# Optimization experiments

Measured on AMD Instinct MI355X. Metric: run time of the kernel, lower is better.

## Reference

```python
"""Hybrid chunk-causal streaming-encoder layer with Hymba-style parallel head groups.

Per layer i:
  x += 1/2 * SwiGLU(RMSNorm(x))                                  (macaron half-FFN #1)
  h = RMSNorm(x);  [u | q | k | v] = h @ w_in                    (one combined input projection)
  y_ssm = GLU(S5(u))                                             (diagonal complex SSM head group)
  y_sb  = StickBreakingAttention(QKNorm(q), QKNorm(k), v)        (stick-breaking head group)
  x += concat(RMSNorm(y_ssm), RMSNorm(y_sb)) @ w_out             (one output projection)
  x += 1/2 * SwiGLU(RMSNorm(x))                                  (macaron half-FFN #2)
  x += RMSNorm((p[i] @ w_ple_proj) * sigmoid(RMSNorm(x) @ w_ple_gate))   (per-layer embedding)
Inputs: x (BATCH, SEQ, D_MODEL) f32, p (DEPTH, BATCH, SEQ, PLE_DIM) f32, parameters stacked over DEPTH.
Output: (BATCH, SEQ, D_MODEL).
"""
import math
import jax
import jax.numpy as jnp
from jax import lax

D_MODEL = 2048
BATCH = 8
SEQ = 4096
DEPTH = 1

CHUNK = 64
PLE_DIM = 256
MIX_WIDTH = D_MODEL
SSM_WIDTH = MIX_WIDTH // 2
SSM_GROUP = 16
SSM_GROUPS = SSM_WIDTH // SSM_GROUP
SSM_STATE = 64
SB_WIDTH = MIX_WIDTH - SSM_WIDTH
SB_HEAD_DIM = 128
SB_HEADS = SB_WIDTH // SB_HEAD_DIM
Q_BLOCK = 128
D_FF = ((8 * D_MODEL // 3 + 255) // 256) * 256
EPS = 1e-6
DT_MIN = 1e-3
DT_MAX = 1e-1
LAMBDA_RE_MAX = -1e-4


def rms_norm(x, gain):
    xf = x.astype(jnp.float32)
    y = xf * lax.rsqrt(jnp.mean(xf * xf, axis=-1, keepdims=True) + EPS)
    return (y * gain.astype(jnp.float32)).astype(x.dtype)


def swiglu(h, w_gate, w_up, w_down):
    return (jax.nn.silu(h @ w_gate) * (h @ w_up)) @ w_down


def _ssm_combine(left, right):
    a_l, b_l = left
    a_r, b_r = right
    return a_l * a_r, a_r * b_l + b_r


def s5_mixer(u, lam_re, lam_im, b_re, b_im, c_re, c_im, log_dt, d_skip, w_glu, b_glu):
    """u: (B, L, SSM_WIDTH) -> (B, L, SSM_WIDTH). Groups of 16 channels share one 64-dim complex diagonal state."""
    bsz, seq, _ = u.shape
    f32 = jnp.float32
    lam = lax.complex(jnp.minimum(lam_re.astype(f32), LAMBDA_RE_MAX), lam_im.astype(f32))
    dt = jnp.exp(log_dt.astype(f32))[:, None]
    lam_bar = jnp.exp(lam * dt)
    b_bar = ((lam_bar - 1.0) / lam)[:, :, None] * lax.complex(b_re.astype(f32), b_im.astype(f32))
    c = lax.complex(c_re.astype(f32), c_im.astype(f32))
    d = d_skip.astype(f32).reshape(SSM_GROUPS, SSM_GROUP)
    n_chunks = seq // CHUNK
    u_c = u.astype(f32).reshape(bsz, n_chunks, CHUNK, SSM_GROUPS, SSM_GROUP).transpose(1, 0, 2, 3, 4)
    a_chunk = jnp.broadcast_to(lam_bar, (bsz, CHUNK, SSM_GROUPS, SSM_STATE))

    def step(state, u_k):
        bu = jnp.einsum("bcgh,gph->bcgp", u_k, b_bar)
        a_cum, s_in = lax.associative_scan(_ssm_combine, (a_chunk, bu), axis=1)
        s = s_in + a_cum * state[:, None]
        y = jnp.real(jnp.einsum("bcgp,ghp->bcgh", s, c)) + d * u_k
        return s[:, -1], y

    state0 = jnp.zeros((bsz, SSM_GROUPS, SSM_STATE), jnp.complex64)
    _, y = lax.scan(step, state0, u_c)
    y = y.transpose(1, 0, 2, 3, 4).reshape(bsz, seq, SSM_WIDTH)
    z = jax.nn.gelu(y)
    out = z * jax.nn.sigmoid(z @ w_glu.astype(f32) + b_glu.astype(f32))
    return out.astype(u.dtype)


def stick_breaking_attention(q, k, v):
    """q, k, v: (B, H, L, Dh) -> (B, H, L, Dh). Strictly causal stick-breaking weights, no softmax, no positions."""
    f32 = jnp.float32
    seq = q.shape[2]
    scale = SB_HEAD_DIM ** -0.5
    qf, kf, vf = q.astype(f32), k.astype(f32), v.astype(f32)
    outs = []
    for blk in range(seq // Q_BLOCK):
        q0 = blk * Q_BLOCK
        k_end = q0 + Q_BLOCK
        z = jnp.einsum("bhqd,bhkd->bhqk", qf[:, :, q0:k_end], kf[:, :, :k_end]) * scale
        q_pos = q0 + jnp.arange(Q_BLOCK)[:, None]
        k_pos = jnp.arange(k_end)[None, :]
        before = k_pos < q_pos
        log_keep = jnp.where(before, jax.nn.log_sigmoid(-z), 0.0)
        log_pass = lax.cumsum(log_keep, axis=3, reverse=True) - log_keep
        w = jnp.where(before, jnp.exp(jax.nn.log_sigmoid(z) + log_pass), 0.0)
        outs.append(jnp.einsum("bhqk,bhkd->bhqd", w, vf[:, :, :k_end]))
    return jnp.concatenate(outs, axis=2).astype(q.dtype)


def setup_inputs(seed: int = 0) -> dict:
    key = jax.random.key(seed)
    ks = iter(jax.random.split(key, 40))
    D, F = D_MODEL, D_FF
    G, H, P = SSM_GROUPS, SSM_GROUP, SSM_STATE

    def nrm(shape, scale):
        return scale * jax.random.normal(next(ks), shape, jnp.float32)

    def gain(n):
        return 1.0 + nrm((DEPTH, n), 0.02)

    n_idx = jnp.arange(P, dtype=jnp.float32)
    return {
        "x": nrm((BATCH, SEQ, D), 1.0),
        "p": nrm((DEPTH, BATCH, SEQ, PLE_DIM), 1.0),
        "ffn1_norm": gain(D),
        "ffn1_w_gate": nrm((DEPTH, D, F), D ** -0.5),
        "ffn1_w_up": nrm((DEPTH, D, F), D ** -0.5),
        "ffn1_w_down": nrm((DEPTH, F, D), F ** -0.5),
        "mix_norm": gain(D),
        "w_in": nrm((DEPTH, D, SSM_WIDTH + 3 * SB_WIDTH), D ** -0.5),
        "ssm_lambda_re": -0.5 + nrm((DEPTH, G, P), 0.01),
        "ssm_lambda_im": math.pi * jnp.broadcast_to(n_idx, (DEPTH, G, P)) + nrm((DEPTH, G, P), 0.01),
        "ssm_b_re": nrm((DEPTH, G, P, H), (2 * H) ** -0.5),
        "ssm_b_im": nrm((DEPTH, G, P, H), (2 * H) ** -0.5),
        "ssm_c_re": nrm((DEPTH, G, H, P), (2 * P) ** -0.5),
        "ssm_c_im": nrm((DEPTH, G, H, P), (2 * P) ** -0.5),
        "ssm_log_dt": jax.random.uniform(next(ks), (DEPTH, G), jnp.float32, math.log(DT_MIN), math.log(DT_MAX)),
        "ssm_d": nrm((DEPTH, SSM_WIDTH), 1.0),
        "ssm_w_glu": nrm((DEPTH, SSM_WIDTH, SSM_WIDTH), SSM_WIDTH ** -0.5),
        "ssm_b_glu": nrm((DEPTH, SSM_WIDTH), 0.01),
        "q_norm": gain(SB_HEAD_DIM),
        "k_norm": gain(SB_HEAD_DIM),
        "out_norm_ssm": gain(SSM_WIDTH),
        "out_norm_sb": gain(SB_WIDTH),
        "w_out": nrm((DEPTH, MIX_WIDTH, D), MIX_WIDTH ** -0.5),
        "ffn2_norm": gain(D),
        "ffn2_w_gate": nrm((DEPTH, D, F), D ** -0.5),
        "ffn2_w_up": nrm((DEPTH, D, F), D ** -0.5),
        "ffn2_w_down": nrm((DEPTH, F, D), F ** -0.5),
        "ple_norm": gain(D),
        "w_ple_gate": nrm((DEPTH, D, D), D ** -0.5),
        "w_ple_proj": nrm((DEPTH, PLE_DIM, D), PLE_DIM ** -0.5),
        "ple_post_norm": gain(D),
    }


def reference(x, p, ffn1_norm, ffn1_w_gate, ffn1_w_up, ffn1_w_down, mix_norm, w_in,
              ssm_lambda_re, ssm_lambda_im, ssm_b_re, ssm_b_im, ssm_c_re, ssm_c_im,
              ssm_log_dt, ssm_d, ssm_w_glu, ssm_b_glu, q_norm, k_norm,
              out_norm_ssm, out_norm_sb, w_out, ffn2_norm, ffn2_w_gate, ffn2_w_up,
              ffn2_w_down, ple_norm, w_ple_gate, w_ple_proj, ple_post_norm):
    bsz, seq, _ = x.shape
    for i in range(DEPTH):
        x = x + 0.5 * swiglu(rms_norm(x, ffn1_norm[i]), ffn1_w_gate[i], ffn1_w_up[i], ffn1_w_down[i])

        h = rms_norm(x, mix_norm[i])
        proj = h @ w_in[i]
        u = proj[..., :SSM_WIDTH]
        q = proj[..., SSM_WIDTH:SSM_WIDTH + SB_WIDTH].reshape(bsz, seq, SB_HEADS, SB_HEAD_DIM)
        k = proj[..., SSM_WIDTH + SB_WIDTH:SSM_WIDTH + 2 * SB_WIDTH].reshape(bsz, seq, SB_HEADS, SB_HEAD_DIM)
        v = proj[..., SSM_WIDTH + 2 * SB_WIDTH:].reshape(bsz, seq, SB_HEADS, SB_HEAD_DIM)

        y_ssm = s5_mixer(u, ssm_lambda_re[i], ssm_lambda_im[i], ssm_b_re[i], ssm_b_im[i],
                         ssm_c_re[i], ssm_c_im[i], ssm_log_dt[i], ssm_d[i], ssm_w_glu[i], ssm_b_glu[i])

        q = rms_norm(q, q_norm[i]).transpose(0, 2, 1, 3)
        k = rms_norm(k, k_norm[i]).transpose(0, 2, 1, 3)
        y_sb = stick_breaking_attention(q, k, v.transpose(0, 2, 1, 3))
        y_sb = y_sb.transpose(0, 2, 1, 3).reshape(bsz, seq, SB_WIDTH)

        mixed = jnp.concatenate([rms_norm(y_ssm, out_norm_ssm[i]), rms_norm(y_sb, out_norm_sb[i])], axis=-1)
        x = x + mixed @ w_out[i]

        x = x + 0.5 * swiglu(rms_norm(x, ffn2_norm[i]), ffn2_w_gate[i], ffn2_w_up[i], ffn2_w_down[i])

        gate = jax.nn.sigmoid(rms_norm(x, ple_norm[i]) @ w_ple_gate[i])
        e = (p[i] @ w_ple_proj[i]) * gate
        x = x + rms_norm(e, ple_post_norm[i])
    return x
```

## Files before the change

### kernel.hip

```cpp
#include <hip/hip_runtime.h>
#include <hip/hip_cooperative_groups.h>
#include <cstdio>
#include <cstdint>
namespace cg = cooperative_groups;
namespace pg8 {
#define PG8_LAS __attribute__((address_space(3)))
typedef unsigned short bf16_t;
typedef short bf16x8 __attribute__((ext_vector_type(8)));
typedef float f32x4 __attribute__((ext_vector_type(4)));
typedef unsigned u32x4 __attribute__((ext_vector_type(4)));
constexpr int BM = 256, BK = 64, HALF = 128, HTB = HALF * BK * 2  , STAGE_BYTES = 8 * HTB, NXCD = 8, WGM = 8;

__host__ __device__ __forceinline__ int lds_byte(int r, int c) { const int st = (r >> 4) * 2 + (c >> 5), rr = r & 15, cc = c & 31, ob = rr * 64 + cc * 2; return st * 1024 + (ob ^ (((ob >> 9) & 1) << 5)); }
__host__ __device__ __forceinline__ void stage_rc(int b, int& R, int& C) { const int st = b / 1024, sb = b % 1024, swz = sb ^ (((sb >> 9) & 1) << 5); R = (st >> 1) * 16 + swz / 64; C = (st & 1) * 32 + (swz % 64) / 2; }
__host__ __device__ __forceinline__ int perm32(int rho) { const int n = rho >> 4, i = rho & 15; return 8 * (i >> 2) + 4 * n + (i & 3); }

struct Unit { int pm, pn, kh, par; };
struct Gemm { const bf16_t* A; const bf16_t* Bt; int M, N, K, KU; };

struct StaticOrder {
    int nM, nN, nwg, G, c;
    __host__ __device__ void init(int M, int N, int G_, int c_) { nM = M / BM; nN = N / BM; nwg = nM * nN; G = G_; c = c_; }
    __host__ __device__ bool next(int i, Unit& u) const {
        const long L = (long)i * G + c; if (L >= nwg) return false;
        int wgid = (int)L; { const int q = nwg / NXCD, r = nwg % NXCD, xcd = wgid % NXCD, off = wgid / NXCD; wgid = (xcd < r ? xcd * (q + 1) : r * (q + 1) + (xcd - r) * q) + off; }
        const int nig = WGM * nN, gid = wgid / nig, fm = gid * WGM, gsz = (nM - fm) < WGM ? (nM - fm) : WGM;
        u.pm = fm + ((wgid % nig) % gsz); u.pn = (wgid % nig) / gsz; u.kh = 0; return true;
    }
    __device__ __forceinline__ void a_ready(const Unit&) const {}
    __device__ __forceinline__ void done(const Unit&) const {}
};

__device__ __forceinline__ unsigned cvt_pk_bf16(float lo, float hi) { unsigned r; asm volatile("v_cvt_pk_bf16_f32 %0, %1, %2" : "=v"(r) : "v"(lo), "v"(hi)); return r; }
struct SplitOrder {
    StaticOrder base;
    __device__ bool next(int i, Unit& u) const { const bool r = base.next(i >> 1, u); u.kh = i & 1; return r; }
    __device__ __forceinline__ void a_ready(const Unit&) const {}
    __device__ __forceinline__ void done(const Unit&) const {}
};
typedef float f32x2 __attribute__((ext_vector_type(2)));
__device__ __forceinline__ float rstd_of(float ss, float inv_n) { return __builtin_amdgcn_rsqf(ss * inv_n + 1e-6f); }
__device__ __forceinline__ float sigmoid_f(float v) { return __builtin_amdgcn_rcpf(1.0f + __builtin_amdgcn_exp2f(-1.4426950408889634f * v)); }
__device__ __forceinline__ float bf_lo(unsigned w) { return __uint_as_float(w << 16); }
__device__ __forceinline__ float bf_hi(unsigned w) { return __uint_as_float(w & 0xffff0000u); }
__device__ __forceinline__ u32x4 pack8(const f32x4 a, const f32x4 b) { u32x4 w; w.x = cvt_pk_bf16(a[0], a[1]); w.y = cvt_pk_bf16(a[2], a[3]); w.z = cvt_pk_bf16(b[0], b[1]); w.w = cvt_pk_bf16(b[2], b[3]); return w; }
__device__ __forceinline__ float sumsq4(const f32x4 a) { return (a[0] * a[0] + a[1] * a[1]) + (a[2] * a[2] + a[3] * a[3]); }

struct EpiSwiGLU {
    static constexpr bool PERM = true, AFTER_DRAIN = false, MID = false, PREF = true;
    bf16_t* O; const float* ss; int ldo; PG8_LAS float* sl;
    __device__ __forceinline__ void prefetch(const Unit& u, int wid, int lane) const {
        if (wid < 4) __builtin_amdgcn_global_load_lds((const unsigned*)(ss + u.pm * BM + 64 * wid + lane), (PG8_LAS unsigned*)(sl + u.par * 256 + 64 * wid), 4, 0, 0);
    }
    __device__ __forceinline__ void operator()(f32x4 (&acc)[2][2][4][2], const Unit& u, int wr, int wc, int fr, int fq) const {
        const int row0 = u.pm * BM + wr * 64 + fr, col0 = u.pn * HALF + wc * 32 + 8 * fq;
#pragma unroll
        for (int ai = 0; ai < 2; ++ai)
#pragma unroll
            for (int m = 0; m < 4; ++m) {
                const int row = row0 + ai * HALF + m * 16; const float r = rstd_of(sl[u.par * 256 + ai * HALF + wr * 64 + m * 16 + fr], 1.0f / 2048.0f);
                f32x4 o[2];
#pragma unroll
                for (int n = 0; n < 2; ++n) { const f32x4 g = acc[ai][0][m][n] * r, uu = acc[ai][1][m][n] * r;
#pragma unroll
                    for (int e = 0; e < 4; ++e) o[n][e] = g[e] * uu[e] * sigmoid_f(g[e]); }
                *(u32x4*)(O + (((size_t)u.pm * (ldo / 64) + (col0 >> 6)) * BM + (ai * HALF + wr * 64 + m * 16 + fr)) * 64 + (col0 & 63)) = pack8(o[0], o[1]);
            }
    }
    __device__ __forceinline__ void mid(f32x4 (&)[2][2][4][2], const Unit&, int, int) const {}
};

template <int MODE, bool XF32> struct EpiResid {
    static constexpr bool PERM = true, AFTER_DRAIN = false, MID = (MODE == 1), PREF = false;
    const float* xin; bf16_t* xb; float* ssout; const float* ssa; const float* ssb;
    __device__ __forceinline__ void mid(f32x4 (&acc)[2][2][4][2], const Unit& u, int wr, int fr) const {
        {
            const int row0 = u.pm * BM + wr * 64 + fr;
#pragma unroll
            for (int ai = 0; ai < 2; ++ai)
#pragma unroll
                for (int m = 0; m < 4; ++m) { const int row = row0 + ai * HALF + m * 16;
                    const float ra = rstd_of(ssa[row], 1.0f / 1024.0f), rb = rstd_of(ssb[row], 1.0f / 1024.0f), ratio = ra * __builtin_amdgcn_rcpf(rb);
#pragma unroll
                    for (int bj = 0; bj < 2; ++bj)
#pragma unroll
                        for (int n = 0; n < 2; ++n) acc[ai][bj][m][n] = acc[ai][bj][m][n] * ratio;
                    asm volatile("" ::: "memory"); }
        }
    }
    __device__ __forceinline__ void operator()(f32x4 (&acc)[2][2][4][2], const Unit& u, int wr, int wc, int fr, int fq) const {
        if (MODE == 1 && u.kh == 0) { mid(acc, u, wr, fr); return; }
        const int row0 = u.pm * BM + wr * 64 + fr, col0 = u.pn * BM + wc * 32 + 8 * fq;
        u32x4 xw[2][4][2]; f32x4 xf[XF32 ? 16 : 1][2];
#pragma unroll
        for (int ai = 0; ai < 2; ++ai)
#pragma unroll
            for (int m = 0; m < 4; ++m)
#pragma unroll
                for (int bj = 0; bj < 2; ++bj) { const size_t off = (size_t)(row0 + ai * HALF + m * 16) * 2048 + col0 + bj * HALF;
                    if constexpr (XF32) { xf[(ai * 4 + m) * 2 + bj][0] = *(const f32x4*)(xin + off); xf[(ai * 4 + m) * 2 + bj][1] = *(const f32x4*)(xin + off + 4); }
                    else xw[ai][m][bj] = *(const u32x4*)(xb + off); }
#pragma unroll
        for (int ai = 0; ai < 2; ++ai)
#pragma unroll
            for (int m = 0; m < 4; ++m) {
                const int row = row0 + ai * HALF + m * 16; const size_t off = (size_t)row * 2048 + col0;
                float sc = 0.5f; if constexpr (MODE == 1) sc = rstd_of(ssb[row], 1.0f / 1024.0f);
                float q = 0.f;
#pragma unroll
                for (int bj = 0; bj < 2; ++bj) {
                    f32x4 x0, x1;
                    if constexpr (XF32) { x0 = xf[(ai * 4 + m) * 2 + bj][0]; x1 = xf[(ai * 4 + m) * 2 + bj][1]; }
                    else { const u32x4 w = xw[ai][m][bj]; x0 = (f32x4){bf_lo(w.x), bf_hi(w.x), bf_lo(w.y), bf_hi(w.y)}; x1 = (f32x4){bf_lo(w.z), bf_hi(w.z), bf_lo(w.w), bf_hi(w.w)}; }
                    const f32x4 v0 = x0 + acc[ai][bj][m][0] * sc, v1 = x1 + acc[ai][bj][m][1] * sc;
                    *(u32x4*)(xb + off + bj * HALF) = pack8(v0, v1);
                    q += sumsq4(v0) + sumsq4(v1);
                }
                q += __shfl_xor(q, 16); q += __shfl_xor(q, 32);
                if (fq == 0 && ssout) atomicAdd(ssout + row, q);
            }
    }
};

struct EpiWin {
    static constexpr bool PERM = true, AFTER_DRAIN = false, MID = false, PREF = false;
    const float* ss; bf16_t *UG, *Q, *K, *V; const float *gq, *gk; PG8_LAS float* xch;
    __device__ __forceinline__ void mid(f32x4 (&)[2][2][4][2], const Unit&, int, int) const {}
    __device__ __forceinline__ void operator()(f32x4 (&acc)[2][2][4][2], const Unit& u, int wr, int wc, int fr, int fq) const {
        const int row0 = u.pm * BM + wr * 64 + fr, seg = u.pn >> 2, lc0 = (u.pn & 3) * BM + wc * 32 + 8 * fq; const float* ssr = ss + row0;
        if (seg == 0) {
#pragma unroll
            for (int ai = 0; ai < 2; ++ai)
#pragma unroll
                for (int m = 0; m < 4; ++m) { const float r = rstd_of(ssr[ai * HALF + m * 16], 1.0f / 2048.0f); const int row = row0 + ai * HALF + m * 16, b = row >> 12, t = row & 4095;
// ... 98 lines not shown

struct EpiPlain {
    static constexpr bool PERM = true, AFTER_DRAIN = false, MID = false, PREF = false;
    bf16_t* O; int ldo;
    __device__ __forceinline__ void mid(f32x4 (&)[2][2][4][2], const Unit&, int, int) const {}
    __device__ __forceinline__ void operator()(f32x4 (&acc)[2][2][4][2], const Unit& u, int wr, int wc, int fr, int fq) const {
        const int row0 = u.pm * BM + wr * 64 + fr, col0 = u.pn * BM + wc * 32 + 8 * fq;
#pragma unroll
        for (int ai = 0; ai < 2; ++ai)
#pragma unroll
            for (int m = 0; m < 4; ++m) { const int row = row0 + ai * HALF + m * 16;
#pragma unroll
                for (int bj = 0; bj < 2; ++bj) *(u32x4*)(O + (size_t)row * ldo + col0 + bj * HALF) = pack8(acc[ai][bj][m][0], acc[ai][bj][m][1]); }
    }
};
template <class Epi, class Sched, bool ALIGN_EPI = false, bool SP2 = false, bool ABLK = false>
__device__ __forceinline__ void gemm_phase(PG8_LAS unsigned char* lds, const Gemm g, const Sched& S, const Epi& E, const int wave_s) {
    unsigned ones_ = ~0u; asm volatile("" : "+s"(ones_));
    const int lane = (int)__builtin_amdgcn_mbcnt_hi(ones_, __builtin_amdgcn_mbcnt_lo(ones_, 0u)), wid = wave_s, tid = wid * 64 + lane, wr = wid >> 2, wc = wid & 3, fr = lane & 15, fq = lane >> 4;
    const int K = g.K, nt = g.KU / BK;
    unsigned voffA[2], voffB[2];
#pragma unroll
    for (int i = 0; i < 2; ++i) { int R, C; stage_rc(tid * 16 + i * 8192, R, C); const int Rb = Epi::PERM ? ((R & ~31) + perm32(R & 31)) : R;
        voffA[i] = ABLK ? (unsigned)(R * BK + C) * 2u : (unsigned)(R * K + C) * 2u; voffB[i] = (unsigned)(Rb * K + C) * 2u; }
    const size_t kstep = (size_t)(BK * 2);
    const size_t hstep = (size_t)HALF * K * 2;
    const size_t tstep = 2 * hstep;
    const size_t kstepA = ABLK ? (size_t)(BM * BK * 2) : kstep, hstepA = ABLK ? (size_t)(HALF * BK * 2) : hstep;
    const unsigned ldsw = (unsigned)wid * 1024u;
    const int aoff = lds_byte(wr * 64 + fr, fq * 8), boff = lds_byte(wc * 32 + fr, fq * 8);
#define PG8_SA(b, h) (((b) * 2 + (h)) * HTB)
#define PG8_SB(b, h) ((4 + (b) * 2 + (h)) * HTB)
#define PG8_STAGE(bufoff, gbase, voff) do { _Pragma("unroll") for (int _i = 0; _i < 2; ++_i) \
        __builtin_amdgcn_global_load_lds((const unsigned*)((const char*)(gbase) + (voff)[_i]), (PG8_LAS unsigned*)(lds + (bufoff) + ldsw + _i * 8192), 16, 0, 0); } while (0)
#define PG8_LDA(dst, b, h) do { _Pragma("unroll") for (int m = 0; m < 4; ++m) _Pragma("unroll") for (int k = 0; k < 2; ++k) dst[m][k] = *(const PG8_LAS bf16x8*)(lds + PG8_SA(b, h) + aoff + m * 2048 + k * 1024); } while (0)
#define PG8_LDB(dst, b, h) do { _Pragma("unroll") for (int n = 0; n < 2; ++n) _Pragma("unroll") for (int k = 0; k < 2; ++k) dst[n][k] = *(const PG8_LAS bf16x8*)(lds + PG8_SB(b, h) + boff + n * 2048 + k * 1024); } while (0)
#define PG8_MMA(ai, bj, At, Bt) do { __builtin_amdgcn_s_setprio(1); _Pragma("unroll") for (int m = 0; m < 4; ++m) _Pragma("unroll") for (int n = 0; n < 2; ++n) _Pragma("unroll") for (int k = 0; k < 2; ++k) \
        acc[ai][bj][m][n] = __builtin_amdgcn_mfma_f32_16x16x32_bf16(Bt[n][k], At[m][k], acc[ai][bj][m][n], 0, 0, 0); __builtin_amdgcn_s_setprio(0); } while (0)
#define PG8_WAIT_V(n) asm volatile("s_waitcnt vmcnt(" #n ")" ::: "memory")
#define PG8_WAIT_L(n) asm volatile("s_waitcnt lgkmcnt(" #n ")" ::: "memory")
#define PG8_BAR __builtin_amdgcn_s_barrier()
#define PG8_SCHED __builtin_amdgcn_sched_barrier(0)
    Unit cur, nxt; int ui = 0;
    if (!S.next(0, cur)) return;
    cur.par = 0;
    if constexpr (Epi::PREF) E.prefetch(cur, wid, lane);
    f32x4 acc[2][2][4][2];
#pragma unroll
    for (int a = 0; a < 2; ++a)
#pragma unroll
        for (int b = 0; b < 2; ++b)
#pragma unroll
            for (int m = 0; m < 4; ++m)
// ... 110 lines not shown
typedef float f32x4 __attribute__((ext_vector_type(4)));
typedef short bf16x8 __attribute__((ext_vector_type(8)));
#define LDS_WAIT() asm volatile("s_waitcnt lgkmcnt(0)" ::: "memory")
using pg8::cvt_pk_bf16;
__device__ __forceinline__ float wave_sum(float v) {
#pragma unroll
    for (int o = 1; o < 64; o <<= 1) v += __shfl_xor(v, o);
    return v;
}
__device__ __forceinline__ f32x4 mfma16(bf16x8 a, bf16x8 b, f32x4 c) { return __builtin_amdgcn_mfma_f32_16x16x32_bf16(a, b, c, 0, 0, 0); }

#ifndef MK_DUP
#define MK_DUP 0u
#endif
constexpr int P0_REP = 1 + (int)(MK_DUP & 1u), P4_REP = 1 + (int)((MK_DUP >> 4) & 1u);
__device__ __forceinline__ void tr_item(const float* W, int K, int N, const float* gain, bf16* WT, int k0, int n0, int dstrow, LAS float* scr, int lane) {
    const int c4 = lane & 15, r0 = lane >> 4;
#pragma unroll 4
    for (int i = 0; i < 16; ++i) { const int kk = 4 * i + r0; f32x4 v = *(const GAS f32x4*)(W + (size_t)(k0 + kk) * N + n0 + 4 * c4); if (gain) v = v * gain[k0 + kk];
        *(LAS f32x4*)(scr + kk * 64 + 4 * (c4 ^ (2 * ((kk >> 3) & 7)))) = v; }
    LDS_WAIT(); asm volatile("" ::: "memory");
    const int c = lane & 7;
#pragma unroll
    for (int ps = 0; ps < 2; ++ps) { const int ng = (lane >> 3) + 8 * ps; f32x4 v[8];
#pragma unroll
        for (int j = 0; j < 8; ++j) v[j] = *(const LAS f32x4*)(scr + (8 * c + j) * 64 + 4 * (ng ^ (2 * c)));
#pragma unroll
        for (int i = 0; i < 4; ++i) { v4u o; o.x = cvt_pk_bf16(v[0][i], v[1][i]); o.y = cvt_pk_bf16(v[2][i], v[3][i]); o.z = cvt_pk_bf16(v[4][i], v[5][i]); o.w = cvt_pk_bf16(v[6][i], v[7][i]);
            *(GAS v4u*)(WT + (size_t)(dstrow + 4 * ng + i) * K + k0 + 8 * c) = o; } }
    LDS_WAIT(); asm volatile("" ::: "memory");
}

struct In {
    const float *x, *p, *ffn1_norm, *ffn1_wg, *ffn1_wu, *ffn1_wd, *mix_norm, *w_in, *lam_re, *lam_im, *b_re, *b_im, *c_re, *c_im, *log_dt, *ssm_d, *w_glu, *b_glu, *q_norm, *k_norm,
        *on_ssm, *on_sb, *w_out, *ffn2_norm, *ffn2_wg, *ffn2_wu, *ffn2_wd, *ple_norm, *w_pg, *w_pp, *ple_post;
};

__device__ __forceinline__ void ssm_build(const In& in, unsigned char* ws, LAS unsigned char* lds, int g, int tid) {
    LAS float* PW = (LAS float*)lds;
    LAS float* CO = PW + 9 * 64 * 2;
    LAS float* CB = CO + 64 * 2;
    LAS float* KT = CB + 64 * 16 * 2;
    LAS float* CR = KT + 2048; LAS float* CI = CR + 1024;
// ... 27 lines not shown
        { const int t = r >> 4, h = r & 15, p = c & 63; const float cr = CR[h * 64 + p], ci = CI[h * 64 + p], pr = PW[((t + 1) * 64 + p) * 2], pi = PW[((t + 1) * 64 + p) * 2 + 1];
          const float v = (c < 64) ? (cr * pr - ci * pi) : -(cr * pi + ci * pr); Mo[i] = (bf16)(cvt_pk_bf16(v, 0.f) & 0xffffu); }
    }
    __syncthreads();
}

__device__ __forceinline__ void p0_prologue(const In& in, float* out, unsigned char* ws, LAS unsigned char* lds, int tid, int lane, int wave) {
    const int G = gridDim.x, bx = blockIdx.x;
    if (bx == 0) { unsigned* bw = (unsigned*)(ws + WS_BAR); for (int i = tid; i < BAR_WORDS; i += NTHREADS) bw[i] = 0u; }
    for (int g = bx; g < NG; g += G) ssm_build(in, ws, lds, g, tid);
    { float* st = (float*)(ws + WS_STAT) + MROWS; for (int i = bx * NTHREADS + tid; i < (ST_N - 1) * MROWS; i += G * NTHREADS) st[i] = 0.f; }
    LAS float* scr = (LAS float*)(lds + wave * 16384);
    const int gw = bx * NWAVES + wave, NGW = G * NWAVES;
    constexpr int I_GU = (DM / 64) * (FF / 64), I_D = (FF / 64) * (DM / 64), I_IN = (DM / 64) * (NIN / 64), I_GLU = (SSMW / 64) * (SSMW / 64), I_SQ = (DM / 64) * (DM / 64), I_PP = (PLE / 64) * (DM / 64);
    constexpr int NITEMS = 4 * I_GU + 2 * I_D + I_IN + I_GLU + 2 * I_SQ + I_PP;
#define TR_ITEM(NI, Wp, Kd, Nd, gainp, dstoff, MODE) \
        if (r < (NI)) { const int nbk = (Nd) / 64, kb = r / nbk, nb = r % nbk, k0 = 64 * kb, n0 = 64 * nb; \
            const int dr = (MODE) == 0 ? n0 : (n0 / 128) * 256 + (n0 % 128) + ((MODE) == 2 ? 128 : 0); \
            tr_item((Wp), (Kd), (Nd), (gainp), (bf16*)(ws + (dstoff)), k0, n0, dr, scr, lane); continue; } r -= (NI);
    for (int it = gw; it < NITEMS * P0_REP; it += NGW) {
        int r = it % NITEMS;
        TR_ITEM(I_GU, in.ffn1_wg, DM, FF, in.ffn1_norm, WS_WGU1, 1)
        TR_ITEM(I_GU, in.ffn1_wu, DM, FF, in.ffn1_norm, WS_WGU1, 2)
        TR_ITEM(I_D, in.ffn1_wd, FF, DM, (const float*)nullptr, WS_WD1, 0)
        TR_ITEM(I_IN, in.w_in, DM, NIN, in.mix_norm, WS_WIN, 0)
        TR_ITEM(I_GLU, in.w_glu, SSMW, SSMW, (const float*)nullptr, WS_WGLU, 0)
        TR_ITEM(I_SQ, in.w_out, DM, DM, (k0 < 1024 ? in.on_ssm : in.on_sb - 1024), WS_WOUT, 0)
        TR_ITEM(I_GU, in.ffn2_wg, DM, FF, in.ffn2_norm, WS_WGU2, 1)
        TR_ITEM(I_GU, in.ffn2_wu, DM, FF, in.ffn2_norm, WS_WGU2, 2)
        TR_ITEM(I_D, in.ffn2_wd, FF, DM, (const float*)nullptr, WS_WD2, 0)
        TR_ITEM(I_SQ, in.w_pg, DM, DM, in.ple_norm, WS_WPG, 0)
        TR_ITEM(I_PP, in.w_pp, PLE, DM, (const float*)nullptr, WS_WPP, 0)
    }
#undef TR_ITEM
    { bf16* XB = (bf16*)(ws + WS_XB); float* ss1 = (float*)(ws + WS_STAT) + ST_SS1 * MROWS;
      for (int mm = gw; mm < MROWS * P0_REP; mm += NGW) { const int m = mm % MROWS; const GAS f32x4* xr = (const GAS f32x4*)(in.x + (size_t)m * DM) + lane; GAS v2u* o = (GAS v2u*)(XB + (size_t)m * DM) + lane; float s = 0.f;
#pragma unroll
          for (int j = 0; j < 8; ++j) { const f32x4 v = xr[64 * j]; s += (v.x * v.x + v.y * v.y) + (v.z * v.z + v.w * v.w); v2u w; w.x = cvt_pk_bf16(v.x, v.y); w.y = cvt_pk_bf16(v.z, v.w); o[64 * j] = w; }
          s = wave_sum(s); if (lane == 0) ss1[m] = s; } }
    { const GAS f32x4* ps = (const GAS f32x4*)in.p; GAS v2u* o = (GAS v2u*)(ws + WS_PB);
      for (int i = bx * NTHREADS + tid; i < MROWS * PLE / 4; i += G * NTHREADS) { const f32x4 v = ps[i]; v2u w; w.x = cvt_pk_bf16(v.x, v.y); w.y = cvt_pk_bf16(v.z, v.w); o[i] = w; } }
}

constexpr int SSM_DROW = 132, SSM_SROW = 136;
__device__ __forceinline__ void ssm_unit(unsigned char* ws, LAS unsigned char* lds, int b, int g, int lane, int wave) {
    const int r16 = lane & 15, q4 = lane >> 4;
    LAS float* DL = (LAS float*)lds; LAS bf16* S0 = (LAS bf16*)(lds + 64 * SSM_DROW * 4);
// ... 245 lines not shown
    in.lam_re = args.in[8]; in.lam_im = args.in[9]; in.b_re = args.in[10]; in.b_im = args.in[11]; in.c_re = args.in[12]; in.c_im = args.in[13]; in.log_dt = args.in[14]; in.ssm_d = args.in[15];
    in.w_glu = args.in[16]; in.b_glu = args.in[17]; in.q_norm = args.in[18]; in.k_norm = args.in[19]; in.on_ssm = args.in[20]; in.on_sb = args.in[21]; in.w_out = args.in[22];
    in.ffn2_norm = args.in[23]; in.ffn2_wg = args.in[24]; in.ffn2_wu = args.in[25]; in.ffn2_wd = args.in[26]; in.ple_norm = args.in[27]; in.w_pg = args.in[28]; in.w_pp = args.in[29]; in.ple_post = args.in[30];
    float* stat = (float*)(ws + WS_STAT);
    bf16* XB = (bf16*)(ws + WS_XB); bf16* ACT = (bf16*)(ws + WS_ACT); bf16* YMIX = (bf16*)(ws + WS_YMIX);
#define PH(k) ((MK_PHASE_MASK >> (k)) & 1u)
#ifndef MK_DUP
#define MK_DUP 0u
#endif
#define NREP(k) (1 + (int)((MK_DUP >> (k)) & 1u))

    { FRESH_IDS p0_prologue(in, out, ws, lds, tid, lane, wave); }
    grid.sync();
    const XcdBarrier xbar = xcd_barrier_post((unsigned*)(ws + WS_BAR), bar_st);
    for (int rep_ = 0; rep_ < NREP(1); ++rep_) { pg8::Gemm g{XB, (const bf16*)(ws + WS_WGU1), MROWS, 2 * FF, DM, DM}; pg8::StaticOrder S; S.init(MROWS, 2 * FF, G, bx);
        pg8::EpiSwiGLU E{ACT, stat + ST_SS1 * MROWS, FF, (LAS float*)(lds + XCH_OFF)}; pg8::gemm_phase<pg8::EpiSwiGLU, pg8::StaticOrder, true, true>(lds, g, S, E, wave_s); }
    xcd_barrier(xbar);
    for (int rep_ = 0; rep_ < NREP(2); ++rep_) { pg8::Gemm g{ACT, (const bf16*)(ws + WS_WD1), MROWS, DM, FF, FF}; pg8::StaticOrder S; S.init(MROWS, DM, G, bx);
        pg8::EpiResid<0, false> E{nullptr, XB, (rep_ + 1 < NREP(2)) ? nullptr : stat + ST_SS2 * MROWS, nullptr, nullptr}; pg8::gemm_phase<pg8::EpiResid<0, false>, pg8::StaticOrder, true, true, true>(lds, g, S, E, wave_s); }
    xcd_barrier(xbar);
    for (int rep_ = 0; rep_ < NREP(3); ++rep_) { pg8::Gemm g{XB, (const bf16*)(ws + WS_WIN), MROWS, NIN, DM, DM}; pg8::StaticOrder S; S.init(MROWS, NIN, G, bx);
        pg8::EpiWin E{stat + ST_SS2 * MROWS, (bf16*)(ws + WS_UG), (bf16*)(ws + WS_Q), (bf16*)(ws + WS_K), (bf16*)(ws + WS_V), in.q_norm, in.k_norm, (LAS float*)(lds + XCH_OFF)};
        pg8::gemm_phase<pg8::EpiWin, pg8::StaticOrder, true, true>(lds, g, S, E, wave_s); }
    xcd_barrier(xbar);
    { FRESH_IDS
        for (int itt = bx; itt < (512 + 2048) * P4_REP; itt += G) { const int it = itt % (512 + 2048);
            if (it < 512) ssm_unit(ws, lds, it >> 6, it & 63, lane, wave);
            else { const int a = it - 512; attn_unit(ws, lds, a >> 8, (a >> 5) & 7, a & 31, tid, lane, wave, itt >= (512 + 2048) * (P4_REP - 1)); }
        }
    }
    xcd_barrier(xbar);
    if (PH(5)) { pg8::Gemm g{(const bf16*)(ws + WS_Z), (const bf16*)(ws + WS_WGLU), MROWS, SSMW, SSMW, SSMW}; pg8::StaticOrder S; S.init(MROWS, SSMW, G, bx);
        pg8::EpiGlu E{(const bf16*)(ws + WS_Z), in.b_glu, YMIX, stat + ST_SSM * MROWS}; pg8::gemm_phase<pg8::EpiGlu, pg8::StaticOrder, true, true>(lds, g, S, E, wave_s); }
    xcd_barrier(xbar);
    if (PH(6)) { pg8::Gemm g{YMIX, (const bf16*)(ws + WS_WOUT), MROWS, DM, DM, DM / 2}; pg8::SplitOrder S; S.base.init(MROWS, DM, G, bx);
        pg8::EpiResid<1, false> E{nullptr, XB, stat + ST_SS3 * MROWS, stat + ST_SSM * MROWS, stat + ST_SB * MROWS}; pg8::gemm_phase<pg8::EpiResid<1, false>, pg8::SplitOrder, true, true>(lds, g, S, E, wave_s); }
    xcd_barrier(xbar);
    if (PH(7)) { pg8::Gemm g{XB, (const bf16*)(ws + WS_WGU2), MROWS, 2 * FF, DM, DM}; pg8::StaticOrder S; S.init(MROWS, 2 * FF, G, bx);
        pg8::EpiSwiGLU E{ACT, stat + ST_SS3 * MROWS, FF, (LAS float*)(lds + XCH_OFF)}; pg8::gemm_phase<pg8::EpiSwiGLU, pg8::StaticOrder, true, true>(lds, g, S, E, wave_s); }
    xcd_barrier(xbar);
    if (PH(8)) { pg8::Gemm g{ACT, (const bf16*)(ws + WS_WD2), MROWS, DM, FF, FF}; pg8::StaticOrder S; S.init(MROWS, DM, G, bx);
        pg8::EpiResid<0, false> E{nullptr, XB, stat + ST_SS4 * MROWS, nullptr, nullptr}; pg8::gemm_phase<pg8::EpiResid<0, false>, pg8::StaticOrder, true, true, true>(lds, g, S, E, wave_s); }
    xcd_barrier(xbar);
    if (PH(9)) { pg8::Gemm g{(const bf16*)(ws + WS_PB), (const bf16*)(ws + WS_WPP), MROWS, DM, PLE, PLE}; pg8::StaticOrder S; S.init(MROWS, DM, G, bx);
        pg8::EpiPlain E{YMIX, DM}; pg8::gemm_phase<pg8::EpiPlain, pg8::StaticOrder, true, true>(lds, g, S, E, wave_s); }
    asm volatile("s_waitcnt vmcnt(0)" ::: "memory"); __syncthreads();
    if (PH(10)) { pg8::Gemm g{XB, (const bf16*)(ws + WS_WPG), MROWS, DM, DM, DM}; pg8::StaticOrder S; S.init(MROWS, DM, G, bx);
        pg8::EpiPle E{YMIX, stat + ST_SS4 * MROWS, (bf16*)(ws + WS_E), stat + ST_SSE * MROWS}; pg8::gemm_phase<pg8::EpiPle, pg8::StaticOrder, true, true>(lds, g, S, E, wave_s); }
    xcd_barrier(xbar);
    if (PH(11)) { FRESH_IDS const bf16* E = (const bf16*)(ws + WS_E); const float* sse = stat + ST_SSE * MROWS; const int gw = bx * NWAVES + wave, NGW = G * NWAVES;
        for (int m = gw; m < MROWS; m += NGW) { const float r = pg8::rstd_of(sse[m], 1.0f / 2048.0f); GAS f32x4* xr = (GAS f32x4*)(out + (size_t)m * DM) + lane; const GAS v2u* xbr = (const GAS v2u*)(XB + (size_t)m * DM) + lane; const GAS v2u* er = (const GAS v2u*)(E + (size_t)m * DM) + lane;
            const GAS f32x4* gp = (const GAS f32x4*)in.ple_post + lane;
#pragma unroll
            for (int j = 0; j < 8; ++j) { const v2u xw = xbr[64 * j]; const v2u w = er[64 * j]; const f32x4 gg = gp[64 * j]; f32x4 v;
                v.x = pg8::bf_lo(xw.x) + pg8::bf_lo(w.x) * r * gg.x; v.y = pg8::bf_hi(xw.x) + pg8::bf_hi(w.x) * r * gg.y; v.z = pg8::bf_lo(xw.y) + pg8::bf_lo(w.y) * r * gg.z; v.w = pg8::bf_hi(xw.y) + pg8::bf_hi(w.y) * r * gg.w; xr[64 * j] = v; } } }
#undef PH
}
// ... 21 lines not shown
```

Measured before the change: 5.486 ms.

## Run second FFN down-projection in FP8 with scaled activations and weights

New measurement: 5.231 ms. -4.7%, faster.

```diff
diff --git a/kernel.hip b/kernel.hip
--- a/kernel.hip
+++ b/kernel.hip
@@ -32,6 +32,13 @@
 };
 
 __device__ __forceinline__ unsigned cvt_pk_bf16(float lo, float hi) { unsigned r; asm volatile("v_cvt_pk_bf16_f32 %0, %1, %2" : "=v"(r) : "v"(lo), "v"(hi)); return r; }
+typedef int i32x4 __attribute__((ext_vector_type(4)));
+typedef int i32x8 __attribute__((ext_vector_type(8)));
+__device__ __forceinline__ i32x8 cat8(bf16x8 a, bf16x8 b) { return __builtin_shufflevector(__builtin_bit_cast(i32x4, a), __builtin_bit_cast(i32x4, b), 0, 1, 2, 3, 4, 5, 6, 7); }
+__device__ __forceinline__ unsigned pack4_fp8(float a, float b, float c, float d) {
+    a = __builtin_fminf(__builtin_fmaxf(a, -448.f), 448.f); b = __builtin_fminf(__builtin_fmaxf(b, -448.f), 448.f); c = __builtin_fminf(__builtin_fmaxf(c, -448.f), 448.f); d = __builtin_fminf(__builtin_fmaxf(d, -448.f), 448.f);
+    int w = __builtin_amdgcn_cvt_pk_fp8_f32(a, b, 0, false); w = __builtin_amdgcn_cvt_pk_fp8_f32(c, d, w, true); return (unsigned)w; }
+constexpr float F8_ACT_SCALE = 8.0f, F8_W_SCALE = 64.0f;
 struct SplitOrder {
     StaticOrder base;
     __device__ bool next(int i, Unit& u) const { const bool r = base.next(i >> 1, u); u.kh = i & 1; return r; }
@@ -46,7 +53,7 @@
 __device__ __forceinline__ u32x4 pack8(const f32x4 a, const f32x4 b) { u32x4 w; w.x = cvt_pk_bf16(a[0], a[1]); w.y = cvt_pk_bf16(a[2], a[3]); w.z = cvt_pk_bf16(b[0], b[1]); w.w = cvt_pk_bf16(b[2], b[3]); return w; }
 __device__ __forceinline__ float sumsq4(const f32x4 a) { return (a[0] * a[0] + a[1] * a[1]) + (a[2] * a[2] + a[3] * a[3]); }
 
-struct EpiSwiGLU {
+template <bool F8OUT> struct EpiSwiGLU {
     static constexpr bool PERM = true, AFTER_DRAIN = false, MID = false, PREF = true;
     bf16_t* O; const float* ss; int ldo; PG8_LAS float* sl;
     __device__ __forceinline__ void prefetch(const Unit& u, int wid, int lane) const {
@@ -64,15 +71,20 @@
                 for (int n = 0; n < 2; ++n) { const f32x4 g = acc[ai][0][m][n] * r, uu = acc[ai][1][m][n] * r;
 #pragma unroll
                     for (int e = 0; e < 4; ++e) o[n][e] = g[e] * uu[e] * sigmoid_f(g[e]); }
+                if constexpr (F8OUT) {
+                    typedef unsigned u32x2 __attribute__((ext_vector_type(2))); u32x2 w8; w8.x = pack4_fp8(o[0][0] * F8_ACT_SCALE, o[0][1] * F8_ACT_SCALE, o[0][2] * F8_ACT_SCALE, o[0][3] * F8_ACT_SCALE);
+                    w8.y = pack4_fp8(o[1][0] * F8_ACT_SCALE, o[1][1] * F8_ACT_SCALE, o[1][2] * F8_ACT_SCALE, o[1][3] * F8_ACT_SCALE);
+                    *(u32x2*)((unsigned char*)O + (((size_t)u.pm * (ldo / 128) + (col0 >> 7)) * BM + (ai * HALF + wr * 64 + m * 16 + fr)) * 128 + (col0 & 127)) = w8;
+                } else
                 *(u32x4*)(O + (((size_t)u.pm * (ldo / 64) + (col0 >> 6)) * BM + (ai * HALF + wr * 64 + m * 16 + fr)) * 64 + (col0 & 63)) = pack8(o[0], o[1]);
             }
     }
     __device__ __forceinline__ void mid(f32x4 (&)[2][2][4][2], const Unit&, int, int) const {}
 };
 
-template <int MODE, bool XF32> struct EpiResid {
+template <int MODE, bool XF32, bool BATCH = true> struct EpiResid {
     static constexpr bool PERM = true, AFTER_DRAIN = false, MID = (MODE == 1), PREF = false;
-    const float* xin; bf16_t* xb; float* ssout; const float* ssa; const float* ssb;
+    const float* xin; bf16_t* xb; float* ssout; const float* ssa; const float* ssb; float alpha;
     __device__ __forceinline__ void mid(f32x4 (&acc)[2][2][4][2], const Unit& u, int wr, int fr) const {
         {
             const int row0 = u.pm * BM + wr * 64 + fr;
@@ -99,25 +111,26 @@
 #pragma unroll
                 for (int bj = 0; bj < 2; ++bj) { const size_t off = (size_t)(row0 + ai * HALF + m * 16) * 2048 + col0 + bj * HALF;
                     if constexpr (XF32) { xf[(ai * 4 + m) * 2 + bj][0] = *(const f32x4*)(xin + off); xf[(ai * 4 + m) * 2 + bj][1] = *(const f32x4*)(xin + off + 4); }
-                    else xw[ai][m][bj] = *(const u32x4*)(xb + off); }
+                    else if constexpr (BATCH) xw[ai][m][bj] = *(const u32x4*)(xb + off); }
 #pragma unroll
         for (int ai = 0; ai < 2; ++ai)
 #pragma unroll
             for (int m = 0; m < 4; ++m) {
                 const int row = row0 + ai * HALF + m * 16; const size_t off = (size_t)row * 2048 + col0;
-                float sc = 0.5f; if constexpr (MODE == 1) sc = rstd_of(ssb[row], 1.0f / 1024.0f);
+                float sc = alpha; if constexpr (MODE == 1) sc = rstd_of(ssb[row], 1.0f / 1024.0f);
                 float q = 0.f;
 #pragma unroll
                 for (int bj = 0; bj < 2; ++bj) {
                     f32x4 x0, x1;
                     if constexpr (XF32) { x0 = xf[(ai * 4 + m) * 2 + bj][0]; x1 = xf[(ai * 4 + m) * 2 + bj][1]; }
-                    else { const u32x4 w = xw[ai][m][bj]; x0 = (f32x4){bf_lo(w.x), bf_hi(w.x), bf_lo(w.y), bf_hi(w.y)}; x1 = (f32x4){bf_lo(w.z), bf_hi(w.z), bf_lo(w.w), bf_hi(w.w)}; }
+                    else { const u32x4 w = BATCH ? xw[ai][m][bj] : *(const u32x4*)(xb + off + bj * HALF); x0 = (f32x4){bf_lo(w.x), bf_hi(w.x), bf_lo(w.y), bf_hi(w.y)}; x1 = (f32x4){bf_lo(w.z), bf_hi(w.z), bf_lo(w.w), bf_hi(w.w)}; }
                     const f32x4 v0 = x0 + acc[ai][bj][m][0] * sc, v1 = x1 + acc[ai][bj][m][1] * sc;
                     *(u32x4*)(xb + off + bj * HALF) = pack8(v0, v1);
                     q += sumsq4(v0) + sumsq4(v1);
                 }
                 q += __shfl_xor(q, 16); q += __shfl_xor(q, 32);
                 if (fq == 0 && ssout) atomicAdd(ssout + row, q);
+                if constexpr (!BATCH) { if (m & 1) asm volatile("" ::: "memory"); }
             }
     }
 };
@@ -246,7 +259,7 @@
                 for (int bj = 0; bj < 2; ++bj) *(u32x4*)(O + (size_t)row * ldo + col0 + bj * HALF) = pack8(acc[ai][bj][m][0], acc[ai][bj][m][1]); }
     }
 };
-template <class Epi, class Sched, bool ALIGN_EPI = false, bool SP2 = false, bool ABLK = false>
+template <class Epi, class Sched, bool ALIGN_EPI = false, bool SP2 = false, bool ABLK = false, bool F8 = false>
 __device__ __forceinline__ void gemm_phase(PG8_LAS unsigned char* lds, const Gemm g, const Sched& S, const Epi& E, const int wave_s) {
     unsigned ones_ = ~0u; asm volatile("" : "+s"(ones_));
     const int lane = (int)__builtin_amdgcn_mbcnt_hi(ones_, __builtin_amdgcn_mbcnt_lo(ones_, 0u)), wid = wave_s, tid = wid * 64 + lane, wr = wid >> 2, wc = wid & 3, fr = lane & 15, fq = lane >> 4;
@@ -264,11 +277,14 @@
 #define PG8_SA(b, h) (((b) * 2 + (h)) * HTB)
 #define PG8_SB(b, h) ((4 + (b) * 2 + (h)) * HTB)
 #define PG8_STAGE(bufoff, gbase, voff) do { _Pragma("unroll") for (int _i = 0; _i < 2; ++_i) \
-        __builtin_amdgcn_global_load_lds((const unsigned*)((const char*)(gbase) + (voff)[_i]), (PG8_LAS unsigned*)(lds + (bufoff) + ldsw + _i * 8192), 16, 0, 0); } while (0)
+        { unsigned _vo = (voff)[_i]; asm volatile("" : "+v"(_vo));     \
+        __builtin_amdgcn_global_load_lds((const unsigned*)((const char*)(gbase) + _vo), (PG8_LAS unsigned*)(lds + (bufoff) + ldsw + _i * 8192), 16, 0, 0); } } while (0)
 #define PG8_LDA(dst, b, h) do { _Pragma("unroll") for (int m = 0; m < 4; ++m) _Pragma("unroll") for (int k = 0; k < 2; ++k) dst[m][k] = *(const PG8_LAS bf16x8*)(lds + PG8_SA(b, h) + aoff + m * 2048 + k * 1024); } while (0)
 #define PG8_LDB(dst, b, h) do { _Pragma("unroll") for (int n = 0; n < 2; ++n) _Pragma("unroll") for (int k = 0; k < 2; ++k) dst[n][k] = *(const PG8_LAS bf16x8*)(lds + PG8_SB(b, h) + boff + n * 2048 + k * 1024); } while (0)
-#define PG8_MMA(ai, bj, At, Bt) do { __builtin_amdgcn_s_setprio(1); _Pragma("unroll") for (int m = 0; m < 4; ++m) _Pragma("unroll") for (int n = 0; n < 2; ++n) _Pragma("unroll") for (int k = 0; k < 2; ++k) \
-        acc[ai][bj][m][n] = __builtin_amdgcn_mfma_f32_16x16x32_bf16(Bt[n][k], At[m][k], acc[ai][bj][m][n], 0, 0, 0); __builtin_amdgcn_s_setprio(0); } while (0)
+#define PG8_MMA(ai, bj, At, Bt) do { __builtin_amdgcn_s_setprio(1); if constexpr (F8) { _Pragma("unroll") for (int m = 0; m < 4; ++m) _Pragma("unroll") for (int n = 0; n < 2; ++n) \
+        acc[ai][bj][m][n] = __builtin_amdgcn_mfma_scale_f32_16x16x128_f8f6f4(cat8(Bt[n][0], Bt[n][1]), cat8(At[m][0], At[m][1]), acc[ai][bj][m][n], 0, 0, 0, 0x7F7F7F7F, 0, 0x7F7F7F7F); } \
+    else { _Pragma("unroll") for (int m = 0; m < 4; ++m) _Pragma("unroll") for (int n = 0; n < 2; ++n) _Pragma("unroll") for (int k = 0; k < 2; ++k) \
+        acc[ai][bj][m][n] = __builtin_amdgcn_mfma_f32_16x16x32_bf16(Bt[n][k], At[m][k], acc[ai][bj][m][n], 0, 0, 0); } __builtin_amdgcn_s_setprio(0); } while (0)
 #define PG8_WAIT_V(n) asm volatile("s_waitcnt vmcnt(" #n ")" ::: "memory")
 #define PG8_WAIT_L(n) asm volatile("s_waitcnt lgkmcnt(" #n ")" ::: "memory")
 #define PG8_BAR __builtin_amdgcn_s_barrier()
@@ -409,7 +425,7 @@
 #define MK_DUP 0u
 #endif
 constexpr int P0_REP = 1 + (int)(MK_DUP & 1u), P4_REP = 1 + (int)((MK_DUP >> 4) & 1u);
-__device__ __forceinline__ void tr_item(const float* W, int K, int N, const float* gain, bf16* WT, int k0, int n0, int dstrow, LAS float* scr, int lane) {
+__device__ __forceinline__ void tr_item(const float* W, int K, int N, const float* gain, bf16* WT, int k0, int n0, int dstrow, LAS float* scr, int lane, float f8s) {
     const int c4 = lane & 15, r0 = lane >> 4;
 #pragma unroll 4
     for (int i = 0; i < 16; ++i) { const int kk = 4 * i + r0; f32x4 v = *(const GAS f32x4*)(W + (size_t)(k0 + kk) * N + n0 + 4 * c4); if (gain) v = v * gain[k0 + kk];
@@ -421,7 +437,10 @@
 #pragma unroll
         for (int j = 0; j < 8; ++j) v[j] = *(const LAS f32x4*)(scr + (8 * c + j) * 64 + 4 * (ng ^ (2 * c)));
 #pragma unroll
-        for (int i = 0; i < 4; ++i) { v4u o; o.x = cvt_pk_bf16(v[0][i], v[1][i]); o.y = cvt_pk_bf16(v[2][i], v[3][i]); o.z = cvt_pk_bf16(v[4][i], v[5][i]); o.w = cvt_pk_bf16(v[6][i], v[7][i]);
+        for (int i = 0; i < 4; ++i) {
+            if (f8s != 0.f) { v2u o8; o8.x = pg8::pack4_fp8(v[0][i] * f8s, v[1][i] * f8s, v[2][i] * f8s, v[3][i] * f8s); o8.y = pg8::pack4_fp8(v[4][i] * f8s, v[5][i] * f8s, v[6][i] * f8s, v[7][i] * f8s);
+                *(GAS v2u*)((GAS unsigned char*)WT + (size_t)(dstrow + 4 * ng + i) * K + k0 + 8 * c) = o8; continue; }
+            v4u o; o.x = cvt_pk_bf16(v[0][i], v[1][i]); o.y = cvt_pk_bf16(v[2][i], v[3][i]); o.z = cvt_pk_bf16(v[4][i], v[5][i]); o.w = cvt_pk_bf16(v[6][i], v[7][i]);
             *(GAS v4u*)(WT + (size_t)(dstrow + 4 * ng + i) * K + k0 + 8 * c) = o; } }
     LDS_WAIT(); asm volatile("" ::: "memory");
 }
@@ -479,23 +498,23 @@
     const int gw = bx * NWAVES + wave, NGW = G * NWAVES;
     constexpr int I_GU = (DM / 64) * (FF / 64), I_D = (FF / 64) * (DM / 64), I_IN = (DM / 64) * (NIN / 64), I_GLU = (SSMW / 64) * (SSMW / 64), I_SQ = (DM / 64) * (DM / 64), I_PP = (PLE / 64) * (DM / 64);
     constexpr int NITEMS = 4 * I_GU + 2 * I_D + I_IN + I_GLU + 2 * I_SQ + I_PP;
-#define TR_ITEM(NI, Wp, Kd, Nd, gainp, dstoff, MODE) \
+#define TR_ITEM(NI, Wp, Kd, Nd, gainp, dstoff, MODE, F8S) \
         if (r < (NI)) { const int nbk = (Nd) / 64, kb = r / nbk, nb = r % nbk, k0 = 64 * kb, n0 = 64 * nb; \
             const int dr = (MODE) == 0 ? n0 : (n0 / 128) * 256 + (n0 % 128) + ((MODE) == 2 ? 128 : 0); \
-            tr_item((Wp), (Kd), (Nd), (gainp), (bf16*)(ws + (dstoff)), k0, n0, dr, scr, lane); continue; } r -= (NI);
+            tr_item((Wp), (Kd), (Nd), (gainp), (bf16*)(ws + (dstoff)), k0, n0, dr, scr, lane, (F8S)); continue; } r -= (NI);
     for (int it = gw; it < NITEMS * P0_REP; it += NGW) {
         int r = it % NITEMS;
-        TR_ITEM(I_GU, in.ffn1_wg, DM, FF, in.ffn1_norm, WS_WGU1, 1)
-        TR_ITEM(I_GU, in.ffn1_wu, DM, FF, in.ffn1_norm, WS_WGU1, 2)
-        TR_ITEM(I_D, in.ffn1_wd, FF, DM, (const float*)nullptr, WS_WD1, 0)
-        TR_ITEM(I_IN, in.w_in, DM, NIN, in.mix_norm, WS_WIN, 0)
-        TR_ITEM(I_GLU, in.w_glu, SSMW, SSMW, (const float*)nullptr, WS_WGLU, 0)
-        TR_ITEM(I_SQ, in.w_out, DM, DM, (k0 < 1024 ? in.on_ssm : in.on_sb - 1024), WS_WOUT, 0)
-        TR_ITEM(I_GU, in.ffn2_wg, DM, FF, in.ffn2_norm, WS_WGU2, 1)
-        TR_ITEM(I_GU, in.ffn2_wu, DM, FF, in.ffn2_norm, WS_WGU2, 2)
-        TR_ITEM(I_D, in.ffn2_wd, FF, DM, (const float*)nullptr, WS_WD2, 0)
-        TR_ITEM(I_SQ, in.w_pg, DM, DM, in.ple_norm, WS_WPG, 0)
-        TR_ITEM(I_PP, in.w_pp, PLE, DM, (const float*)nullptr, WS_WPP, 0)
+        TR_ITEM(I_GU, in.ffn1_wg, DM, FF, in.ffn1_norm, WS_WGU1, 1, 0.f)
+        TR_ITEM(I_GU, in.ffn1_wu, DM, FF, in.ffn1_norm, WS_WGU1, 2, 0.f)
+        TR_ITEM(I_D, in.ffn1_wd, FF, DM, (const float*)nullptr, WS_WD1, 0, 0.f)
+        TR_ITEM(I_IN, in.w_in, DM, NIN, in.mix_norm, WS_WIN, 0, 0.f)
+        TR_ITEM(I_GLU, in.w_glu, SSMW, SSMW, (const float*)nullptr, WS_WGLU, 0, 0.f)
+        TR_ITEM(I_SQ, in.w_out, DM, DM, (k0 < 1024 ? in.on_ssm : in.on_sb - 1024), WS_WOUT, 0, 0.f)
+        TR_ITEM(I_GU, in.ffn2_wg, DM, FF, in.ffn2_norm, WS_WGU2, 1, 0.f)
+        TR_ITEM(I_GU, in.ffn2_wu, DM, FF, in.ffn2_norm, WS_WGU2, 2, 0.f)
+        TR_ITEM(I_D, in.ffn2_wd, FF, DM, (const float*)nullptr, WS_WD2, 0, pg8::F8_W_SCALE)
+        TR_ITEM(I_SQ, in.w_pg, DM, DM, in.ple_norm, WS_WPG, 0, 0.f)
+        TR_ITEM(I_PP, in.w_pp, PLE, DM, (const float*)nullptr, WS_WPP, 0, 0.f)
     }
 #undef TR_ITEM
     { bf16* XB = (bf16*)(ws + WS_XB); float* ss1 = (float*)(ws + WS_STAT) + ST_SS1 * MROWS;
@@ -771,10 +790,10 @@
     grid.sync();
     const XcdBarrier xbar = xcd_barrier_post((unsigned*)(ws + WS_BAR), bar_st);
     for (int rep_ = 0; rep_ < NREP(1); ++rep_) { pg8::Gemm g{XB, (const bf16*)(ws + WS_WGU1), MROWS, 2 * FF, DM, DM}; pg8::StaticOrder S; S.init(MROWS, 2 * FF, G, bx);
-        pg8::EpiSwiGLU E{ACT, stat + ST_SS1 * MROWS, FF, (LAS float*)(lds + XCH_OFF)}; pg8::gemm_phase<pg8::EpiSwiGLU, pg8::StaticOrder, true, true>(lds, g, S, E, wave_s); }
+        pg8::EpiSwiGLU<false> E{ACT, stat + ST_SS1 * MROWS, FF, (LAS float*)(lds + XCH_OFF)}; pg8::gemm_phase<pg8::EpiSwiGLU<false>, pg8::StaticOrder, true, true>(lds, g, S, E, wave_s); }
     xcd_barrier(xbar);
     for (int rep_ = 0; rep_ < NREP(2); ++rep_) { pg8::Gemm g{ACT, (const bf16*)(ws + WS_WD1), MROWS, DM, FF, FF}; pg8::StaticOrder S; S.init(MROWS, DM, G, bx);
-        pg8::EpiResid<0, false> E{nullptr, XB, (rep_ + 1 < NREP(2)) ? nullptr : stat + ST_SS2 * MROWS, nullptr, nullptr}; pg8::gemm_phase<pg8::EpiResid<0, false>, pg8::StaticOrder, true, true, true>(lds, g, S, E, wave_s); }
+        pg8::EpiResid<0, false> E{nullptr, XB, (rep_ + 1 < NREP(2)) ? nullptr : stat + ST_SS2 * MROWS, nullptr, nullptr, 0.5f}; pg8::gemm_phase<pg8::EpiResid<0, false>, pg8::StaticOrder, true, true, true>(lds, g, S, E, wave_s); }
     xcd_barrier(xbar);
     for (int rep_ = 0; rep_ < NREP(3); ++rep_) { pg8::Gemm g{XB, (const bf16*)(ws + WS_WIN), MROWS, NIN, DM, DM}; pg8::StaticOrder S; S.init(MROWS, NIN, G, bx);
         pg8::EpiWin E{stat + ST_SS2 * MROWS, (bf16*)(ws + WS_UG), (bf16*)(ws + WS_Q), (bf16*)(ws + WS_K), (bf16*)(ws + WS_V), in.q_norm, in.k_norm, (LAS float*)(lds + XCH_OFF)};
@@ -791,13 +810,13 @@
         pg8::EpiGlu E{(const bf16*)(ws + WS_Z), in.b_glu, YMIX, stat + ST_SSM * MROWS}; pg8::gemm_phase<pg8::EpiGlu, pg8::StaticOrder, true, true>(lds, g, S, E, wave_s); }
     xcd_barrier(xbar);
     if (PH(6)) { pg8::Gemm g{YMIX, (const bf16*)(ws + WS_WOUT), MROWS, DM, DM, DM / 2}; pg8::SplitOrder S; S.base.init(MROWS, DM, G, bx);
-        pg8::EpiResid<1, false> E{nullptr, XB, stat + ST_SS3 * MROWS, stat + ST_SSM * MROWS, stat + ST_SB * MROWS}; pg8::gemm_phase<pg8::EpiResid<1, false>, pg8::SplitOrder, true, true>(lds, g, S, E, wave_s); }
+        pg8::EpiResid<1, false> E{nullptr, XB, stat + ST_SS3 * MROWS, stat + ST_SSM * MROWS, stat + ST_SB * MROWS, 0.f}; pg8::gemm_phase<pg8::EpiResid<1, false>, pg8::SplitOrder, true, true>(lds, g, S, E, wave_s); }
     xcd_barrier(xbar);
     if (PH(7)) { pg8::Gemm g{XB, (const bf16*)(ws + WS_WGU2), MROWS, 2 * FF, DM, DM}; pg8::StaticOrder S; S.init(MROWS, 2 * FF, G, bx);
-        pg8::EpiSwiGLU E{ACT, stat + ST_SS3 * MROWS, FF, (LAS float*)(lds + XCH_OFF)}; pg8::gemm_phase<pg8::EpiSwiGLU, pg8::StaticOrder, true, true>(lds, g, S, E, wave_s); }
+        pg8::EpiSwiGLU<true> E{ACT, stat + ST_SS3 * MROWS, FF, (LAS float*)(lds + XCH_OFF)}; pg8::gemm_phase<pg8::EpiSwiGLU<true>, pg8::StaticOrder, true, true>(lds, g, S, E, wave_s); }
     xcd_barrier(xbar);
-    if (PH(8)) { pg8::Gemm g{ACT, (const bf16*)(ws + WS_WD2), MROWS, DM, FF, FF}; pg8::StaticOrder S; S.init(MROWS, DM, G, bx);
-        pg8::EpiResid<0, false> E{nullptr, XB, stat + ST_SS4 * MROWS, nullptr, nullptr}; pg8::gemm_phase<pg8::EpiResid<0, false>, pg8::StaticOrder, true, true, true>(lds, g, S, E, wave_s); }
+    if (PH(8)) { pg8::Gemm g{ACT, (const bf16*)(ws + WS_WD2), MROWS, DM, FF / 2, FF / 2}; pg8::StaticOrder S; S.init(MROWS, DM, G, bx);
+        pg8::EpiResid<0, false, false> E{nullptr, XB, stat + ST_SS4 * MROWS, nullptr, nullptr, 0.5f / (pg8::F8_ACT_SCALE * pg8::F8_W_SCALE)}; pg8::gemm_phase<pg8::EpiResid<0, false, false>, pg8::StaticOrder, true, true, true, true>(lds, g, S, E, wave_s); }
     xcd_barrier(xbar);
     if (PH(9)) { pg8::Gemm g{(const bf16*)(ws + WS_PB), (const bf16*)(ws + WS_WPP), MROWS, DM, PLE, PLE}; pg8::StaticOrder S; S.init(MROWS, DM, G, bx);
         pg8::EpiPlain E{YMIX, DM}; pg8::gemm_phase<pg8::EpiPlain, pg8::StaticOrder, true, true>(lds, g, S, E, wave_s); }
```
